# Kernel tuning notes

Hardware: AMD Instinct MI355X
Metric: run time of the kernel (lower is better)

Reference implementation:

```python
import math
import jax, jax.numpy as jnp
from jax import lax

D_MODEL = 1024
BATCH = 1
SEQ = 16384
DEPTH = 1
DEC_BATCH = 8
DEC_SEQ = 32
PAST_LEN = 1024

CHUNK = 64
BAND_PREV = 8
BAND = (BAND_PREV + 1) * CHUNK
REL_CLIP = 128
H_A = 8
HD_A = 64
H_B = 4
HD_B = 64
ROT_DIM = HD_B // 4
ROPE_THETA = 500000.0
N_MEM = 256
H_M = 4
HD_M = D_MODEL // H_M
D_FF = 2816
CONV_W = 3
Q_BLOCK = 128
LN_EPS = 1e-5
DEEPNORM_ALPHA = (2.0 * DEPTH) ** 0.25
DEEPNORM_BETA = (8.0 * DEPTH) ** -0.25
A_WIDTH = H_A * HD_A
B_WIDTH = H_B * 2 * HD_B
MIX_WIDTH = A_WIDTH + B_WIDTH
QKV_DIM = 3 * A_WIDTH + 3 * B_WIDTH


def layer_norm(x, g, b):
    xf = x.astype(jnp.float32)
    mu = jnp.mean(xf, -1, keepdims=True)
    var = jnp.mean(jnp.square(xf - mu), -1, keepdims=True)
    return ((xf - mu) * lax.rsqrt(var + LN_EPS) * g.astype(jnp.float32) + b.astype(jnp.float32)).astype(x.dtype)


def partial_rope(x, pos):
    half = ROT_DIM // 2
    inv = ROPE_THETA ** (-jnp.arange(0, ROT_DIM, 2, dtype=jnp.float32) / ROT_DIM)
    ang = pos.astype(jnp.float32)[:, None] * inv[None, :]
    shp = (1, pos.shape[0]) + (1,) * (x.ndim - 3) + (half,)
    cos, sin = jnp.cos(ang).reshape(shp), jnp.sin(ang).reshape(shp)
    xr = x[..., :ROT_DIM].astype(jnp.float32)
    x1, x2 = xr[..., :half], xr[..., half:]
    rot = jnp.concatenate([x1 * cos - x2 * sin, x2 * cos + x1 * sin], -1)
    return jnp.concatenate([rot.astype(x.dtype), x[..., ROT_DIM:]], -1)


def project_groups(h, w_qkv, pos):
    B, S, _ = h.shape
    z = h @ w_qkv
    qa, ka, va, qb, kb, vb = jnp.split(z, [A_WIDTH, 2 * A_WIDTH, 3 * A_WIDTH, 3 * A_WIDTH + B_WIDTH, 3 * A_WIDTH + 2 * B_WIDTH], axis=-1)
    qa = qa.reshape(B, S, H_A, HD_A)
    ka = ka.reshape(B, S, H_A, HD_A)
    va = va.reshape(B, S, H_A, HD_A)
    qb = partial_rope(qb.reshape(B, S, H_B, 2, HD_B), pos)
    kb = partial_rope(kb.reshape(B, S, H_B, 2, HD_B), pos)
    vb = vb.reshape(B, S, H_B, 2 * HD_B)
    return qa, ka, va, qb, kb, vb


def rel_bias_lookup(rel_bias, rel):
    return rel_bias[:, jnp.clip(rel, -REL_CLIP, REL_CLIP) + REL_CLIP].astype(jnp.float32)


def chunk_band_attn_prompt(q, k, v, rel_bias):
    B, S, H, D = q.shape
    nc = S // CHUNK
    qc = q.reshape(B, nc, CHUNK, H, D)
    pad = ((0, 0), (BAND_PREV * CHUNK, 0), (0, 0), (0, 0))
    kp = jnp.pad(k, pad).reshape(B, nc + BAND_PREV, CHUNK, H, D)
    vp = jnp.pad(v, pad).reshape(B, nc + BAND_PREV, CHUNK, H, D)
    idx = jnp.arange(nc)[:, None] + jnp.arange(BAND_PREV + 1)[None, :]
    kb = kp[:, idx].reshape(B, nc, BAND, H, D)
    vb = vp[:, idx].reshape(B, nc, BAND, H, D)
    s = jnp.einsum('bcqhd,bckhd->bhcqk', qc, kb, preferred_element_type=jnp.float32) * (D ** -0.5)
    koff = jnp.arange(BAND) - BAND_PREV * CHUNK
    rel = jnp.arange(CHUNK)[:, None] - koff[None, :]
    s = s + rel_bias_lookup(rel_bias, rel)[None, :, None]
    valid = (jnp.arange(nc)[:, None] * CHUNK + koff[None, :]) >= 0
    s = jnp.where(valid[None, None, :, None, :], s, -jnp.inf)
    p = jax.nn.softmax(s, axis=-1)
    o = jnp.einsum('bhcqk,bckhd->bcqhd', p, vb.astype(jnp.float32))
    return o.reshape(B, S, H, D).astype(q.dtype)


def chunk_band_attn_sample(q, k_new, v_new, k_past, v_past, rel_bias):
    P, T, D = k_past.shape[1], q.shape[1], q.shape[-1]
    k = jnp.concatenate([k_past, k_new], 1)
    v = jnp.concatenate([v_past, v_new], 1)
    s = jnp.einsum('bqhd,bkhd->bhqk', q, k, preferred_element_type=jnp.float32) * (D ** -0.5)
    koff = jnp.concatenate([jnp.arange(P) - P, jnp.arange(T)])
    rel = jnp.arange(T)[:, None] - koff[None, :]
    s = s + rel_bias_lookup(rel_bias, rel)[None]
    p = jax.nn.softmax(s, axis=-1)
    return jnp.einsum('bhqk,bkhd->bqhd', p, v.astype(jnp.float32)).astype(q.dtype)


def diff_attn_block(q, k, v, q_chunk, k_chunk, lam, lam_init, subln_g):
    s = jnp.einsum('bqhmd,bkhmd->bmhqk', q, k, preferred_element_type=jnp.float32) * (HD_B ** -0.5)
    vis = k_chunk[None, :] <= q_chunk[:, None]
    s = jnp.where(vis, s, -jnp.inf)
    p = jax.nn.softmax(s, axis=-1)
    a = p[:, 0] - lam * p[:, 1]
    o = jnp.einsum('bhqk,bkhe->bqhe', a, v.astype(jnp.float32))
    o = o * lax.rsqrt(jnp.mean(o * o, -1, keepdims=True) + LN_EPS) * subln_g.astype(jnp.float32) * (1.0 - lam_init)
    return o.astype(v.dtype)


def diff_attn_prompt(q, k, v, lam, lam_init, subln_g):
    B, S = q.shape[:2]
    nb = S // Q_BLOCK
    chunk_id = jnp.arange(S) // CHUNK
    qs = jnp.moveaxis(q.reshape(B, nb, Q_BLOCK, H_B, 2, HD_B), 1, 0)
    qc = chunk_id.reshape(nb, Q_BLOCK)
    o = lax.map(lambda a: diff_attn_block(a[0], k, v, a[1], chunk_id, lam, lam_init, subln_g), (qs, qc))
    return jnp.moveaxis(o, 0, 1).reshape(B, S, H_B, 2 * HD_B)


def diff_attn_sample(q, k_new, v_new, k_past, v_past, lam, lam_init, subln_g):
    P, T = k_past.shape[1], q.shape[1]
    k = jnp.concatenate([k_past, k_new], 1)
    v = jnp.concatenate([v_past, v_new], 1)
    k_chunk = jnp.concatenate([jnp.arange(P), P + jnp.arange(T)]) // CHUNK
    q_chunk = (P + jnp.arange(T)) // CHUNK
    return diff_attn_block(q, k, v, q_chunk, k_chunk, lam, lam_init, subln_g)


def merge_groups(oa, ob, w_o):
    B, S = oa.shape[:2]
    return jnp.concatenate([oa.reshape(B, S, A_WIDTH), ob.reshape(B, S, B_WIDTH)], -1) @ w_o


def mem_kv(mem, w_mk, w_mv):
    B = mem.shape[0]
    return (mem @ w_mk).reshape(B, N_MEM, H_M, HD_M), (mem @ w_mv).reshape(B, N_MEM, H_M, HD_M)


def mem_attn(x, mk, mv, w_mq, w_mo):
    B, S, _ = x.shape
    q = (x @ w_mq).reshape(B, S, H_M, HD_M)
    s = jnp.einsum('bqhd,bkhd->bhqk', q, mk, preferred_element_type=jnp.float32) * (HD_M ** -0.5)
    p = jax.nn.softmax(s, axis=-1)
    o = jnp.einsum('bhqk,bkhd->bqhd', p, mv.astype(jnp.float32)).astype(x.dtype)
    return o.reshape(B, S, D_MODEL) @ w_mo


def conv_ffn(x, conv_past, w_up, conv_w, conv_b, w_down):
    S = x.shape[1]
    u = jnp.concatenate([conv_past, x @ w_up], 1)
    c = sum(u[:, j:j + S] * conv_w[j] for j in range(CONV_W)) + conv_b
    gate, val = jnp.split(c, 2, axis=-1)
    return (jax.nn.silu(gate) * val) @ w_down, u[:, -(CONV_W - 1):]


def layer_tail(x, mix, mk, mv, conv_past, ln1_g, ln1_b, w_mq, w_mo, ln2_g, ln2_b, w_up, conv_w, conv_b, w_down, ln3_g, ln3_b):
    x = layer_norm(DEEPNORM_ALPHA * x + mix, ln1_g, ln1_b)
    x = layer_norm(DEEPNORM_ALPHA * x + mem_attn(x, mk, mv, w_mq, w_mo), ln2_g, ln2_b)
    f, conv_new = conv_ffn(x, conv_past, w_up, conv_w, conv_b, w_down)
    x = layer_norm(DEEPNORM_ALPHA * x + f, ln3_g, ln3_b)
    return x, conv_new


def setup_inputs(seed: int = 0) -> dict:
    key = jax.random.key(seed)
    ks = jax.random.split(key, 40)
    a_cache = min(BAND_PREV * CHUNK, PAST_LEN)
    n = lambda i, shape, scale=1.0: jax.random.normal(ks[i], shape, jnp.float32) * scale
    L = DEPTH
    return {
        "x_prompt": n(0, (BATCH, SEQ, D_MODEL)),
        "x_sample": n(1, (DEC_BATCH, DEC_SEQ, D_MODEL)),
        "mem_prompt": n(2, (BATCH, N_MEM, D_MODEL)),
        "cache_a_k": n(3, (L, DEC_BATCH, a_cache, H_A, HD_A)),
        "cache_a_v": n(4, (L, DEC_BATCH, a_cache, H_A, HD_A)),
        "cache_b_k": n(5, (L, DEC_BATCH, PAST_LEN, H_B, 2, HD_B)),
        "cache_b_v": n(6, (L, DEC_BATCH, PAST_LEN, H_B, 2 * HD_B)),
        "cache_mem_k": n(7, (L, DEC_BATCH, N_MEM, H_M, HD_M)),
        "cache_mem_v": n(8, (L, DEC_BATCH, N_MEM, H_M, HD_M)),
        "state_conv": n(9, (L, DEC_BATCH, CONV_W - 1, 2 * D_FF)),
        "w_qkv": n(10, (L, D_MODEL, QKV_DIM), D_MODEL ** -0.5),
        "rel_bias": n(11, (L, H_A, 2 * REL_CLIP + 1), 0.2),
        "lambda_q1": n(12, (L, HD_B), 0.1),
        "lambda_k1": n(13, (L, HD_B), 0.1),
        "lambda_q2": n(14, (L, HD_B), 0.1),
        "lambda_k2": n(15, (L, HD_B), 0.1),
        "subln_g": 1.0 + n(16, (L, 2 * HD_B), 0.02),
        "w_o": n(17, (L, MIX_WIDTH, D_MODEL), MIX_WIDTH ** -0.5 * DEEPNORM_BETA),
        "ln1_g": 1.0 + n(18, (L, D_MODEL), 0.02),
        "ln1_b": n(19, (L, D_MODEL), 0.02),
        "w_mq": n(20, (L, D_MODEL, D_MODEL), D_MODEL ** -0.5),
        "w_mk": n(21, (L, D_MODEL, D_MODEL), D_MODEL ** -0.5),
        "w_mv": n(22, (L, D_MODEL, D_MODEL), D_MODEL ** -0.5),
        "w_mo": n(23, (L, D_MODEL, D_MODEL), D_MODEL ** -0.5 * DEEPNORM_BETA),
        "ln2_g": 1.0 + n(24, (L, D_MODEL), 0.02),
        "ln2_b": n(25, (L, D_MODEL), 0.02),
        "w_up": n(26, (L, D_MODEL, 2 * D_FF), D_MODEL ** -0.5),
        "conv_w": n(27, (L, CONV_W, 2 * D_FF), CONV_W ** -0.5),
        "conv_b": n(28, (L, 2 * D_FF), 0.02),
        "w_down": n(29, (L, D_FF, D_MODEL), D_FF ** -0.5 * DEEPNORM_BETA),
        "ln3_g": 1.0 + n(30, (L, D_MODEL), 0.02),
        "ln3_b": n(31, (L, D_MODEL), 0.02),
    }


def reference(x_prompt, x_sample, mem_prompt, cache_a_k, cache_a_v, cache_b_k, cache_b_v, cache_mem_k, cache_mem_v, state_conv,
              w_qkv, rel_bias, lambda_q1, lambda_k1, lambda_q2, lambda_k2, subln_g, w_o, ln1_g, ln1_b,
              w_mq, w_mk, w_mv, w_mo, ln2_g, ln2_b, w_up, conv_w, conv_b, w_down, ln3_g, ln3_b):
    xp, xs = x_prompt, x_sample
    B, S = xp.shape[:2]
    Bd, T = xs.shape[:2]
    P = cache_b_k.shape[2]
    pos_p = jnp.arange(S)
    pos_s = P + jnp.arange(T)
    keep = min(BAND_PREV * CHUNK, S)
    akp, avp, bkp, bvp, mkp, mvp, cvp = [], [], [], [], [], [], []
    aks, avs, bks, bvs, cvs = [], [], [], [], []
    for l in range(DEPTH):
        lam_init = 0.8 - 0.6 * math.exp(-0.3 * l)
        lam = (jnp.exp(jnp.sum(lambda_q1[l].astype(jnp.float32) * lambda_k1[l].astype(jnp.float32)))
               - jnp.exp(jnp.sum(lambda_q2[l].astype(jnp.float32) * lambda_k2[l].astype(jnp.float32))) + lam_init)
        tail = (ln1_g[l], ln1_b[l], w_mq[l], w_mo[l], ln2_g[l], ln2_b[l], w_up[l], conv_w[l], conv_b[l], w_down[l], ln3_g[l], ln3_b[l])
        qa, ka, va, qb, kb, vb = project_groups(xp, w_qkv[l], pos_p)
        oa = chunk_band_attn_prompt(qa, ka, va, rel_bias[l])
        ob = diff_attn_prompt(qb, kb, vb, lam, lam_init, subln_g[l])
# ... rest of the reference not shown
```

## Files before the change

### kernel.hip

```cpp
#include <hip/hip_runtime.h>
#include <cstdio>
#include <cstdint>

#define LAS __attribute__((address_space(3)))
#define GAS __attribute__((address_space(1)))
typedef unsigned short bf16_t;
typedef short bf16x8 __attribute__((ext_vector_type(8)));
typedef short s16x4 __attribute__((ext_vector_type(4)));
typedef float f32x2 __attribute__((ext_vector_type(2)));
typedef float f32x4 __attribute__((ext_vector_type(4)));
typedef float f32x16 __attribute__((ext_vector_type(16)));
typedef unsigned u32x2 __attribute__((ext_vector_type(2)));
typedef unsigned u32x4 __attribute__((ext_vector_type(4)));
typedef __bf16 bf16x2_t __attribute__((ext_vector_type(2)));

constexpr int DM = 1024, SEQ = 16384, NSAMP = 256, MROWS = SEQ + NSAMP;
constexpr int NQKV = 3072, DFF = 2816, DFF2 = 5632;
constexpr float LN_EPS = 1e-5f;
constexpr float ALPHA = 1.189207115002721f;
constexpr float LOG2E = 1.4426950408889634f;
constexpr float C2 = 0.125f * LOG2E;
constexpr float C2M = 0.0625f * LOG2E;
constexpr size_t OFF_Y = 0, OFF_AKP = 17039360, OFF_AVP = 17301504, OFF_BKP = 17563648, OFF_BVP = 25952256, OFF_MKP = 34340864, OFF_MVP = 34603008,
                 OFF_CVP = 34865152, OFF_AKS = 34876416, OFF_AVS = 35007488, OFF_BKS = 35138560, OFF_BVS = 35269632, OFF_CVS = 35400704;
constexpr size_t MiB = 1u << 20;
constexpr size_t WS_CTL = 0, CTL_ZERO_BYTES = 1 * MiB;
constexpr size_t WS_ROPE = 1 * MiB, WS_BT = 2 * MiB, WS_LAM = 2 * MiB + 32768;
constexpr size_t WS_WQKV = 3 * MiB, WS_WO = 9 * MiB, WS_WMQ = 11 * MiB, WS_WMKV = 13 * MiB, WS_WMO = 17 * MiB, WS_WUP = 19 * MiB, WS_WDN = 30 * MiB;
constexpr size_t WS_MEMB = 36 * MiB, WS_MKB = 36 * MiB + 512 * 1024, WS_MVB = 37 * MiB;
constexpr size_t WS_KAS = 38 * MiB, WS_VAS = 42 * MiB + 512 * 1024, WS_KBS = 47 * MiB, WS_VBS = 55 * MiB + 512 * 1024, WS_MKS = 64 * MiB, WS_MVS = 68 * MiB;
constexpr size_t WS_QKVB = 72 * MiB, WS_XB = 170 * MiB, WS_OD = 170 * MiB, WS_MIXA = 203 * MiB, WS_X1B = 203 * MiB, WS_X2B = 203 * MiB + 4096;
constexpr size_t WS_QM = 72 * MiB, WS_OM = 105 * MiB, WS_H = 72 * MiB;
constexpr size_t WS_SQKV = 236 * MiB, WS_SMIXA = 238 * MiB, WS_SOD = 238 * MiB + 512 * 1024, WS_SX1B = 239 * MiB, WS_SX2B = 239 * MiB + 512 * 1024, WS_SQM = 240 * MiB, WS_SOM = 240 * MiB + 512 * 1024, WS_SH = 241 * MiB;
constexpr int CW_TEAM = 8192;
constexpr int TEAM_S = 24, TEAM_J0 = 29;

__device__ __forceinline__ unsigned cvtpk(float lo, float hi) { f32x2 v = {lo, hi}; bf16x2_t b = __builtin_convertvector(v, bf16x2_t); return __builtin_bit_cast(unsigned, b); }
__device__ __forceinline__ bf16_t f2bf(float f) { return (bf16_t)(cvtpk(f, 0.f) & 0xffffu); }

namespace pg8 {
constexpr int BM = 256, BK = 64, HALF = 128, HTB = HALF * BK * 2, STAGE_BYTES = 8 * HTB, NXCD = 8, WGM = 8;
__host__ __device__ __forceinline__ int lds_byte(int r, int c) { const int st = (r >> 4) * 2 + (c >> 5), rr = r & 15, cc = c & 31, ob = rr * 64 + cc * 2; return st * 1024 + (ob ^ (((ob >> 9) & 1) << 5)); }
__host__ __device__ __forceinline__ void stage_rc(int b, int& R, int& C) { const int st = b / 1024, sb = b % 1024, swz = sb ^ (((sb >> 9) & 1) << 5); R = (st >> 1) * 16 + swz / 64; C = (st & 1) * 32 + (swz % 64) / 2; }
__host__ __device__ __forceinline__ int perm32(int rho) { const int n = rho >> 4, i = rho & 15; return 8 * (i >> 2) + 4 * n + (i & 3); }
struct Unit { int pm, pn; };
struct Gemm { const bf16_t* A; const bf16_t* Bt; int lda, ldb, K; };
struct StaticOrder {
    int nM, nN, nwg, G, c, pm0;
    __host__ __device__ void init(int nM_, int nN_, int G_, int c_, int pm0_ = 0) { nM = nM_; nN = nN_; nwg = nM * nN; G = G_; c = c_; pm0 = pm0_; }
    __host__ __device__ bool next(int i, Unit& u) const {
        const long L = (long)i * G + c; if (L >= nwg) return false;
        int wgid = (int)L; { const int q = nwg / NXCD, r = nwg % NXCD, xcd = wgid % NXCD, off = wgid / NXCD; wgid = (xcd < r ? xcd * (q + 1) : r * (q + 1) + (xcd - r) * q) + off; }
        const int nig = WGM * nN, gid = wgid / nig, fm = gid * WGM, gsz = (nM - fm) < WGM ? (nM - fm) : WGM;
        u.pm = pm0 + fm + ((wgid % nig) % gsz); u.pn = (wgid % nig) / gsz; return true;
    }
};
template <class Epi, int AMODE, bool ALIGN_EPI, bool SP2>
__device__ __forceinline__ void gemm_phase(LAS unsigned char* lds, const Gemm g, const StaticOrder& S, const Epi& E) {
    const int tid = threadIdx.x, wid = __builtin_amdgcn_readfirstlane(tid >> 6), lane = tid & 63, wr = wid >> 2, wc = wid & 3, fr = lane & 15, fq = lane >> 4;
    const int K = g.K, nt = K / BK;
    unsigned voffA[2], voffB[2];
#pragma unroll
    for (int i = 0; i < 2; ++i) { int R, C; stage_rc(tid * 16 + i * 8192, R, C); const int Rb = Epi::PERM ? ((R & ~31) + perm32(R & 31)) : R;
        const int Ra = (AMODE == 1) ? (62 * (R >> 6) + (R & 63)) : R;
        voffA[i] = (unsigned)(Ra * g.lda + C) * 2u; voffB[i] = (unsigned)(Rb * g.ldb + C) * 2u; }
    const size_t kstep = (size_t)(BK * 2);
    const size_t hstepA = (size_t)((AMODE == 1) ? 124 : 128) * g.lda * 2, hstepB = (size_t)HALF * g.ldb * 2;
    const unsigned ldsw = (unsigned)wid * 1024u;
    const int aoff = lds_byte(wr * 64 + fr, fq * 8), boff = lds_byte(wc * 32 + fr, fq * 8);
#define PG8_TILEA(pm) ((const char*)g.A + (ptrdiff_t)((AMODE == 1) ? (248 * (pm) - 2) : (256 * (pm))) * g.lda * 2)
#define PG8_TILEB(pn) ((const char*)g.Bt + (size_t)(256 * (pn)) * g.ldb * 2)
#define PG8_SA(b, h) (((b) * 2 + (h)) * HTB)
#define PG8_SB(b, h) ((4 + (b) * 2 + (h)) * HTB)
#define PG8_STAGE(bufoff, gbase, voff) do { _Pragma("unroll") for (int _i = 0; _i < 2; ++_i) \
        __builtin_amdgcn_global_load_lds((const unsigned*)((const char*)(gbase) + (voff)[_i]), (LAS unsigned*)(lds + (bufoff) + ldsw + _i * 8192), 16, 0, 0); } while (0)
#define PG8_LDA(dst, b, h) do { _Pragma("unroll") for (int m = 0; m < 4; ++m) _Pragma("unroll") for (int k = 0; k < 2; ++k) dst[m][k] = *(const LAS bf16x8*)(lds + PG8_SA(b, h) + aoff + m * 2048 + k * 1024); } while (0)
#define PG8_LDB(dst, b, h) do { _Pragma("unroll") for (int n = 0; n < 2; ++n) _Pragma("unroll") for (int k = 0; k < 2; ++k) dst[n][k] = *(const LAS bf16x8*)(lds + PG8_SB(b, h) + boff + n * 2048 + k * 1024); } while (0)
#define PG8_MMA(ai, bj, At, Bt) do { __builtin_amdgcn_s_setprio(1); _Pragma("unroll") for (int m = 0; m < 4; ++m) _Pragma("unroll") for (int n = 0; n < 2; ++n) _Pragma("unroll") for (int k = 0; k < 2; ++k) \
        acc[ai][bj][m][n] = __builtin_amdgcn_mfma_f32_16x16x32_bf16(Bt[n][k], At[m][k], acc[ai][bj][m][n], 0, 0, 0); __builtin_amdgcn_s_setprio(0); } while (0)
#define PG8_WAIT_V(n) asm volatile("s_waitcnt vmcnt(" #n ")" ::: "memory")
#define PG8_WAIT_L(n) asm volatile("s_waitcnt lgkmcnt(" #n ")" ::: "memory")
#define PG8_BAR __builtin_amdgcn_s_barrier()
// ... 120 lines not shown
                    }
                    float* fo = nullptr;
                    if (region == 1 || region == 2) {
                        if (pm == 64) fo = out + (region == 1 ? OFF_AKS : OFF_AVS) + (size_t)(grow - SEQ) * 512 + cr;
                        else if (grow >= SEQ - 512) fo = out + (region == 1 ? OFF_AKP : OFF_AVP) + (size_t)(grow - (SEQ - 512)) * 512 + cr;
                    } else if (region == 4 || region == 5) {
                        if (pm == 64) fo = out + (region == 4 ? OFF_BKS : OFF_BVS) + (size_t)(grow - SEQ) * 512 + cr;
                        else fo = out + (region == 4 ? OFF_BKP : OFF_BVP) + (size_t)grow * 512 + cr;
                    }
                    if (fo) { *(f32x4*)fo = v0; *(f32x4*)(fo + 4) = v1; }
                    u32x4 w; w.x = cvtpk(v0[0] * sc, v0[1] * sc); w.y = cvtpk(v0[2] * sc, v0[3] * sc); w.z = cvtpk(v1[0] * sc, v1[1] * sc); w.w = cvtpk(v1[2] * sc, v1[3] * sc);
                    *(u32x4*)(qkvb + (size_t)grow * NQKV + c8) = w;
                    if (pm == 64) { const int b = (grow - SEQ) >> 5, t = (grow - SEQ) & 31;
                        if (region == 1) *(u32x4*)(kas + ((size_t)(b * 544 + 512 + t)) * 512 + cr) = w;
                        else if (region == 2) *(u32x4*)(vas + ((size_t)(b * 544 + 512 + t)) * 512 + cr) = w;
                        else if (region == 4) *(u32x4*)(kbs + ((size_t)(b * 1056 + 1024 + t)) * 512 + cr) = w;
                        else if (region == 5) *(u32x4*)(vbs + ((size_t)(b * 1056 + 1024 + t)) * 512 + cr) = w; }
                }
            }
    }
};
struct EpiMemKV {
    static constexpr bool PERM = true;
    float* out; bf16_t *mkb, *mvb;
    __device__ __forceinline__ void operator()(const f32x4 (&acc)[2][2][4][2], const Unit& u, int wr, int wc, int fr, int fq) const {
        const bool isv = u.pn >= 4;
        float* fb = out + (isv ? OFF_MVP : OFF_MKP); bf16_t* bb = isv ? mvb : mkb;
#pragma unroll
        for (int ai = 0; ai < 2; ++ai)
#pragma unroll
            for (int m = 0; m < 4; ++m) { const int lr = ai * 128 + wr * 64 + m * 16 + fr;
#pragma unroll
                for (int bj = 0; bj < 2; ++bj) { const f32x4 v0 = acc[ai][bj][m][0], v1 = acc[ai][bj][m][1];
                    const int c8 = (u.pn & 3) * 256 + bj * 128 + wc * 32 + fq * 8;
                    *(f32x4*)(fb + (size_t)lr * 1024 + c8) = v0; *(f32x4*)(fb + (size_t)lr * 1024 + c8 + 4) = v1;
                    u32x4 w; w.x = cvtpk(v0[0], v0[1]); w.y = cvtpk(v0[2], v0[3]); w.z = cvtpk(v1[0], v1[1]); w.w = cvtpk(v1[2], v1[3]);
                    *(u32x4*)(bb + (size_t)lr * 1024 + c8) = w; } }
    }
};
struct EpiResid {
    static constexpr bool PERM = false;
    const float* base0; const float* base1; float* out;
    __device__ __forceinline__ void operator()(const f32x4 (&acc)[2][2][4][2], const Unit& u, int wr, int wc, int fr, int fq) const {
#pragma unroll
        for (int ai = 0; ai < 2; ++ai)
#pragma unroll
            for (int m = 0; m < 4; ++m) { const int grow = u.pm * 256 + ai * 128 + wr * 64 + m * 16 + fr;
                const float* bp = (u.pm < 64) ? base0 + (size_t)grow * DM : base1 + (size_t)(grow - SEQ) * DM; float* op = out + (size_t)grow * DM;
#pragma unroll
                for (int bj = 0; bj < 2; ++bj)
#pragma unroll
                    for (int n = 0; n < 2; ++n) { const int col = u.pn * 256 + bj * 128 + wc * 32 + n * 16 + fq * 4;
                        const f32x4 b = *(const f32x4*)(bp + col); *(f32x4*)(op + col) = b * ALPHA + acc[ai][bj][m][n]; } }
    }
};
struct EpiBf16S {
    static constexpr bool PERM = true;
    bf16_t* O; int ldc; float scale;
    __device__ __forceinline__ void operator()(const f32x4 (&acc)[2][2][4][2], const Unit& u, int wr, int wc, int fr, int fq) const {
#pragma unroll
// ... 425 lines not shown
        u32x4 o; o.x = cvtpk(s[0 * 33], s[1 * 33]); o.y = cvtpk(s[2 * 33], s[3 * 33]); o.z = cvtpk(s[4 * 33], s[5 * 33]); o.w = cvtpk(s[6 * 33], s[7 * 33]);
        *(u32x4*)(WT + (size_t)(orow0 + n) * K + k0 + 8 * c) = o; }
    LDS_WAIT(); asm volatile("" ::: "memory");
}
__device__ __forceinline__ void sincos_d(double a, double& s, double& c) {
    const double k = __builtin_rint(a * 0.63661977236758134308);
    double r = __builtin_fma(-k, 1.57079632679489655800e+00, a); r = __builtin_fma(-k, 6.12323399573676603587e-17, r);
    const double r2 = r * r;
    double sp = -7.6471637318198164759e-13; sp = sp * r2 + 1.6059043836821614599e-10; sp = sp * r2 - 2.5052108385441718775e-08; sp = sp * r2 + 2.7557319223985890653e-06;
    sp = sp * r2 - 1.9841269841269841270e-04; sp = sp * r2 + 8.3333333333333333333e-03; sp = sp * r2 - 1.6666666666666666667e-01; const double sr = r + r * r2 * sp;
    double cp = 4.7794773323873852974e-14; cp = cp * r2 - 1.1470745597729724714e-11; cp = cp * r2 + 2.0876756987868098979e-09; cp = cp * r2 - 2.7557319223985890653e-07;
    cp = cp * r2 + 2.4801587301587301587e-05; cp = cp * r2 - 1.3888888888888888889e-03; cp = cp * r2 + 4.1666666666666666667e-02; cp = cp * r2 - 0.5; const double cr = 1.0 + r2 * cp;
    const int q = ((int)k) & 3;
    s = (q == 0) ? sr : (q == 1) ? cr : (q == 2) ? -sr : -cr;
    c = (q == 0) ? cr : (q == 1) ? -sr : (q == 2) ? -cr : sr;
}

struct Args { const float* in[32]; float* out; unsigned char* ws; int ph_lo, ph_hi, li, pad; };

__global__ void __launch_bounds__(NWAVES * 64, 2) mk_fwd(Args args) {
    extern __shared__ __attribute__((aligned(16))) unsigned char lds_raw[];
    LAS unsigned char* lds = (LAS unsigned char*)lds_raw;
    volatile LAS unsigned* MISC = (volatile LAS unsigned*)(lds + MISC_OFF);
    const int tid = threadIdx.x, lane = tid & 63, wave = __builtin_amdgcn_readfirstlane(tid >> 6);
    const int G = gridDim.x, bx = blockIdx.x;
    const int gw = bx * NWAVES + wave, NGW = G * NWAVES;
    unsigned char* ws = args.ws; float* out = args.out;
    gu32* ctl = (gu32*)(ws + WS_CTL);
    for (int u = tid; u < (LDS_BYTES - LDSCTL_OFF) / 4; u += NWAVES * 64) ((LAS unsigned*)(lds + LDSCTL_OFF))[u] = 0u;
    __syncthreads();
    XcdBarrier bar; bar.bar = (unsigned*)(ctl + CW_BAR); bar.x = 0; bar.st = nullptr;
    if (N_LAUNCHES == 1) bar = xcd_barrier_post((unsigned*)(ctl + CW_BAR), MISC + 8);
#define GRID_BAR() do { if (N_LAUNCHES == 1) xcd_barrier(bar); } while (0)
    const int lo = args.ph_lo, hi_ph = args.ph_hi;
#define IN(k) (lo <= (k) && (k) < hi_ph)
#define SEAM(k) do { if (IN(k) && IN((k) + 1)) GRID_BAR(); } while (0)

    const float* x_prompt = args.in[0]; const float* x_sample = args.in[1]; const float* mem_prompt = args.in[2];
#define Wqkv_t ((bf16_t*)(ws + WS_WQKV))
#define Wo_t ((bf16_t*)(ws + WS_WO))
#define Wmq_t ((bf16_t*)(ws + WS_WMQ))
#define Wmkv_t ((bf16_t*)(ws + WS_WMKV))
#define Wmo_t ((bf16_t*)(ws + WS_WMO))
#define Wup_t ((bf16_t*)(ws + WS_WUP))
#define Wdn_t ((bf16_t*)(ws + WS_WDN))
#define MEMB ((bf16_t*)(ws + WS_MEMB))
#define MKB ((bf16_t*)(ws + WS_MKB))
#define MVB ((bf16_t*)(ws + WS_MVB))
#define KAS ((bf16_t*)(ws + WS_KAS))
#define VAS ((bf16_t*)(ws + WS_VAS))
#define KBS ((bf16_t*)(ws + WS_KBS))
#define VBS ((bf16_t*)(ws + WS_VBS))
// ... 19 lines not shown
            _Pragma("unroll") for (int j = 0; j < 4; ++j) { v[j] = xr[64 * j]; s += (v[j][0] + v[j][1]) + (v[j][2] + v[j][3]); } \
            const float mean = wave_sum(s) * (1.f / DM); float s2 = 0.f; \
            _Pragma("unroll") for (int j = 0; j < 4; ++j) { v[j] = v[j] - mean; s2 += (v[j][0] * v[j][0] + v[j][1] * v[j][1]) + (v[j][2] * v[j][2] + v[j][3] * v[j][3]); } \
            const float rstd = 1.f / sqrtf(wave_sum(s2) * (1.f / DM) + LN_EPS); \
            _Pragma("unroll") for (int j = 0; j < 4; ++j) { const f32x4 gg = *((const f32x4*)(gp) + lane + 64 * j), bb = *((const f32x4*)(bp) + lane + 64 * j); \
                const f32x4 y = v[j] * rstd * gg + bb; xr[64 * j] = y; \
                if (XO) { u32x2 w; w.x = cvtpk(y[0], y[1]); w.y = cvtpk(y[2], y[3]); *((u32x2*)((bf16_t*)(XO) + (size_t)m * DM) + lane + 64 * j) = w; } } \
        } } while (0)
#define COMBINE_ROWS(ODp, MXp, r0, r1, w_, nw_) do { \
        const float lam = LAMP[0]; const int h = lane >> 4, d0 = (lane & 15) * 8; \
        const f32x4 g0 = *(const f32x4*)(args.in[16] + d0), g1 = *(const f32x4*)(args.in[16] + d0 + 4); \
        for (int m = (r0) + (w_); m < (r1); m += (nw_)) { \
            const u32x4 a = *(const u32x4*)((ODp) + (size_t)m * DM + h * 256 + d0), b = *(const u32x4*)((ODp) + (size_t)m * DM + h * 256 + 128 + d0); \
            float o[8]; float ss = 0.f; \
            _Pragma("unroll") for (int j = 0; j < 4; ++j) { const unsigned ua = a[j], ub = b[j]; \
                o[2 * j] = __uint_as_float(ua << 16) - lam * __uint_as_float(ub << 16); o[2 * j + 1] = __uint_as_float(ua & 0xffff0000u) - lam * __uint_as_float(ub & 0xffff0000u); \
                ss += o[2 * j] * o[2 * j] + o[2 * j + 1] * o[2 * j + 1]; } \
            ss += __shfl_xor(ss, 1); ss += __shfl_xor(ss, 2); ss += __shfl_xor(ss, 4); ss += __shfl_xor(ss, 8); \
            const float rn = 0.8f / sqrtf(ss * (1.f / 128.f) + LN_EPS); \
            u32x4 w; w.x = cvtpk(o[0] * rn * g0[0], o[1] * rn * g0[1]); w.y = cvtpk(o[2] * rn * g0[2], o[3] * rn * g0[3]); w.z = cvtpk(o[4] * rn * g1[0], o[5] * rn * g1[1]); w.w = cvtpk(o[6] * rn * g1[2], o[7] * rn * g1[3]); \
            *(u32x4*)((MXp) + (size_t)m * DM + 512 + h * 128 + d0) = w; \
        } } while (0)
    if (IN(0)) REP(0) {
        LAS float* scr = (LAS float*)(lds + wave * 16384);
        {
            constexpr int I_QKV = 16 * 96, I_SQ = 16 * 32, I_UP = 16 * 176, I_DN = 44 * 32;
            constexpr int NITEMS = I_QKV + 5 * I_SQ + I_UP + I_DN;
            for (int it = gw; it < NITEMS; it += NGW) {
                int r = it;
                if (r < I_QKV) { const int kb = r / 96, nb = r % 96; p0_transpose_item(args.in[10], 1024, 3072, Wqkv_t, kb * 64, nb * 32, nb * 32, scr, lane); continue; } r -= I_QKV;
                if (r < I_SQ) { const int kb = r / 32, nb = r % 32; p0_transpose_item(args.in[17], 1024, 1024, Wo_t, kb * 64, nb * 32, nb * 32, scr, lane); continue; } r -= I_SQ;
                if (r < I_SQ) { const int kb = r / 32, nb = r % 32; p0_transpose_item(args.in[20], 1024, 1024, Wmq_t, kb * 64, nb * 32, nb * 32, scr, lane); continue; } r -= I_SQ;
                if (r < I_SQ) { const int kb = r / 32, nb = r % 32; p0_transpose_item(args.in[21], 1024, 1024, Wmkv_t, kb * 64, nb * 32, nb * 32, scr, lane); continue; } r -= I_SQ;
                if (r < I_SQ) { const int kb = r / 32, nb = r % 32; p0_transpose_item(args.in[22], 1024, 1024, Wmkv_t, kb * 64, nb * 32, 1024 + nb * 32, scr, lane); continue; } r -= I_SQ;
                if (r < I_SQ) { const int kb = r / 32, nb = r % 32; p0_transpose_item(args.in[23], 1024, 1024, Wmo_t, kb * 64, nb * 32, nb * 32, scr, lane); continue; } r -= I_SQ;
                if (r < I_UP) { const int kb = r / 176, nb = r % 176, n0 = nb * 32, bj = n0 / DFF, f = n0 % DFF; p0_transpose_item(args.in[26], 1024, DFF2, Wup_t, kb * 64, n0, 256 * (f / 128) + 128 * bj + (f % 128), scr, lane); continue; } r -= I_UP;
                { const int kb = r / 32, nb = r % 32; p0_transpose_item(args.in[29], DFF, 1024, Wdn_t, kb * 64, nb * 32, nb * 32, scr, lane); }
            }
        }
        for (int m = gw; m < MROWS + 256; m += NGW) {
            const float* src = (m < SEQ) ? x_prompt + (size_t)m * DM : (m < MROWS) ? x_sample + (size_t)(m - SEQ) * DM : mem_prompt + (size_t)(m - MROWS) * DM;
            bf16_t* dst = (m < MROWS) ? XB + (size_t)m * DM : MEMB + (size_t)(m - MROWS) * DM;
#pragma unroll
            for (int j = 0; j < 4; ++j) { const f32x4 v = *((const f32x4*)src + lane + 64 * j); u32x2 w; w.x = cvtpk(v[0], v[1]); w.y = cvtpk(v[2], v[3]); *((u32x2*)dst + lane + 64 * j) = w; }
        }
        {
// ... 8 lines not shown
                w.x = cvtpk(v[0], v[1]); w.y = cvtpk(v[2], v[3]); *(u32x2*)(VBS + (size_t)b * 1056 * 512 + (size_t)rem * 4) = w; }
            for (int i = gt; i < 8 * 256 * 256; i += NT) {
                const f32x4 a = *((const f32x4*)args.in[7] + i), v = *((const f32x4*)args.in[8] + i); u32x2 w;
                w.x = cvtpk(a[0], a[1]); w.y = cvtpk(a[2], a[3]); *(u32x2*)(MKS + (size_t)i * 4) = w;
                w.x = cvtpk(v[0], v[1]); w.y = cvtpk(v[2], v[3]); *(u32x2*)(MVS + (size_t)i * 4) = w; }
            for (int i = gt; i < SEQ * 8; i += NT) { const int pos = i >> 3, j = i & 7;
                const double inv = (j == 0) ? 1.0 : (j == 1) ? 0.19392274474868576 : (j == 2) ? 0.03760603093086393 : (j == 3) ? 0.007292664737217109 : (j == 4) ? 0.001414213562373095 :
                                   (j == 5) ? 0.0002742481756762073 : (j == 6) ? 5.318295896944988e-05 : 1.031338537721246e-05;
                double s, c; sincos_d((double)pos * inv, s, c); ROPE[(size_t)pos * 16 + j] = (float)c; ROPE[(size_t)pos * 16 + 8 + j] = (float)s; }
            for (int i = gt; i < 8 * 640; i += NT) { const int h = i / 640, rel = (i % 640) - 63; const int cl = rel < -128 ? -128 : (rel > 128 ? 128 : rel);
                BT[i] = args.in[11][h * 257 + cl + 128] * LOG2E; }
            if (gt == 0) { float s1 = 0.f, s2 = 0.f; for (int d = 0; d < 64; ++d) { s1 += args.in[12][d] * args.in[13][d]; s2 += args.in[14][d] * args.in[15][d]; }
                LAMP[0] = expf(s1) - expf(s2) + 0.2f; }
        }
    }
    SEAM(0);
    if (IN(1)) REP(1) {
        pg8::Gemm g{XB, Wqkv_t, DM, DM, DM}; pg8::StaticOrder S; S.init(64, 12, G, bx);
        pg8::EpiQKV E{QKVB, out, ROPE, KAS, VAS, KBS, VBS};
        pg8::gemm_phase<pg8::EpiQKV, 0, true, true>(lds, g, S, E);
    }
    SEAM(1);
    if (IN(2)) {
      const int xcd = bx & 7, jx = bx >> 3;
      if (jx < TEAM_J0) {
        LAS unsigned char* wl = lds + wave * 8192;
        REP(2) {
            for (int k = 0; k < 5; ++k) {
                const int i = (k & 1) ? (k + 1) * TEAM_J0 - 1 - jx : k * TEAM_J0 + jx;
                if (i >= 128) break;
                const int qb = 63 - (i >> 1), vh = i & 1, hm = xcd;
                attn_body::attn_unit<8>(qb, (const bf16_t*)(ws + WS_QKVB) + 1536 + hm * 64, (const bf16_t*)(ws + WS_QKVB) + 2048 + hm * 64, (const bf16_t*)(ws + WS_QKVB) + 2560 + (hm >> 1) * 128 + vh * 64, NQKV,
                                        (bf16_t*)(ws + WS_OD) + hm * 128 + vh * 64, DM, (char*)lds_raw);
            }
            __syncthreads();
        }
        const int agw = (xcd * TEAM_J0 + jx) * NWAVES + wave, ANW = 8 * TEAM_J0 * NWAVES;
        REP(20) for (int u = agw; u < 4096; u += ANW) {
            const int qblk = u >> 3, h = u & 7, c = qblk >> 1, klo = (64 * c - 512) < 0 ? 0 : (64 * c - 512), nk = 64 * c + 64 - klo;
            gsa_wave<64, true>(QKVB + (size_t)(qblk * 32) * NQKV + h * 64, NQKV, QKVB + (size_t)klo * NQKV + 512 + h * 64, NQKV, QKVB + (size_t)klo * NQKV + 1024 + h * 64, NQKV, nk,
                               BT + h * 640, qblk * 32 - klo + 63, MIXA + (size_t)(qblk * 32) * DM + h * 64, DM, wl, lane);
        }
      } else {
        const int ts = (jx - TEAM_J0) * 8 + xcd, tgw = ts * NWAVES + wave, TNW = TEAM_S * NWAVES;
        unsigned tb = 0;
#define TEAM_BAR() do { ++tb; team_barrier((unsigned*)(ctl + CW_TEAM), (unsigned)TEAM_S * tb); } while (0)
        LAS unsigned char* wl = lds + wave * 8192;
        bf16_t* SQKV = (bf16_t*)(ws + WS_SQKV); bf16_t* SMIXA = (bf16_t*)(ws + WS_SMIXA); bf16_t* SOD = (bf16_t*)(ws + WS_SOD);
        { pg8::Gemm g{XB, Wqkv_t, DM, DM, DM}; pg8::StaticOrder S; S.init(1, 12, TEAM_S, ts, 64);
          pg8::EpiQKV E{SQKV - (size_t)SEQ * NQKV, out, ROPE, KAS, VAS, KBS, VBS};
          pg8::gemm_phase<pg8::EpiQKV, 0, true, true>(lds, g, S, E); }
        { pg8::Gemm g{MEMB, Wmkv_t, DM, DM, DM}; pg8::StaticOrder S; S.init(1, 8, TEAM_S, (ts + TEAM_S - 12) % TEAM_S);
          pg8::EpiMemKV E{out, MKB, MVB};
          pg8::gemm_phase<pg8::EpiMemKV, 0, true, true>(lds, g, S, E); }
        TEAM_BAR();
        for (int u = tgw; u < 192; u += TNW) {
            if (u < 64) { const int b = u >> 3, h = u & 7;
                gsa_wave<64, true>(SQKV + (size_t)(b * 32) * NQKV + h * 64, NQKV, KAS + (size_t)b * 544 * 512 + h * 64, 512, VAS + (size_t)b * 544 * 512 + h * 64, 512, 544,
                                   BT + h * 640, 512 + 63, SMIXA + (size_t)(b * 32) * DM + h * 64, DM, wl, lane);
            } else { const int v = u - 64, b = v >> 4, hmv = v & 15, hm = hmv >> 1, vh = hmv & 1;
                gsa_wave<64, false>(SQKV + (size_t)(b * 32) * NQKV + 1536 + hm * 64, NQKV, KBS + (size_t)b * 1056 * 512 + hm * 64, 512, VBS + (size_t)b * 1056 * 512 + (hm >> 1) * 128 + vh * 64, 512, 1056,
                                    nullptr, 0, SOD + (size_t)(b * 32) * DM + hm * 128 + vh * 64, DM, wl, lane);
            }
        }
        TEAM_BAR();
        COMBINE_ROWS(SOD, SMIXA, 0, NSAMP, tgw, TNW);
        TEAM_BAR();
        { pg8::Gemm g{SMIXA - (size_t)SEQ * DM, Wo_t, DM, DM, DM}; pg8::StaticOrder S; S.init(1, 4, TEAM_S, ts, 64);
          pg8::EpiResid E{x_prompt, x_sample, R};
          pg8::gemm_phase<pg8::EpiResid, 0, true, true>(lds, g, S, E); }
        TEAM_BAR();
        LN_PASS(args.in[18], args.in[19], (bf16_t*)(ws + WS_SX1B) - (size_t)SEQ * DM, SEQ, MROWS, tgw, TNW);
        TEAM_BAR();
        { pg8::Gemm g{(bf16_t*)(ws + WS_SX1B) - (size_t)SEQ * DM, Wmq_t, DM, DM, DM}; pg8::StaticOrder S; S.init(1, 4, TEAM_S, ts, 64);
          pg8::EpiBf16S E{(bf16_t*)(ws + WS_SQM) - (size_t)SEQ * DM, DM, C2M};
          pg8::gemm_phase<pg8::EpiBf16S, 0, true, true>(lds, g, S, E); }
// ... 1 lines not shown
        for (int u = tgw; u < 128; u += TNW) { const int b = u >> 4, h = (u >> 2) & 3, vc = u & 3;
            gsa_wave<256, false>((bf16_t*)(ws + WS_SQM) + (size_t)(b * 32) * DM + h * 256, DM, MKS + (size_t)b * 256 * 1024 + h * 256, DM, MVS + (size_t)b * 256 * 1024 + h * 256 + vc * 64, DM, 256, nullptr, 0,
                                 (bf16_t*)(ws + WS_SOM) + (size_t)(b * 32) * DM + h * 256 + vc * 64, DM, wl, lane); }
        TEAM_BAR();
        { pg8::Gemm g{(bf16_t*)(ws + WS_SOM) - (size_t)SEQ * DM, Wmo_t, DM, DM, DM}; pg8::StaticOrder S; S.init(1, 4, TEAM_S, ts, 64);
          pg8::EpiResid E{R, R + (size_t)SEQ * DM, R};
          pg8::gemm_phase<pg8::EpiResid, 0, true, true>(lds, g, S, E); }
        TEAM_BAR();
        LN_PASS(args.in[24], args.in[25], (bf16_t*)(ws + WS_SX2B) - (size_t)SEQ * DM, SEQ, MROWS, tgw, TNW);
        TEAM_BAR();
        { pg8::Gemm g{(bf16_t*)(ws + WS_SX2B), Wup_t, DM, DM, DM}; pg8::StaticOrder S; S.init(1, 22, TEAM_S, ts);
          pg8::EpiUpConv<true> E{(bf16_t*)(ws + WS_SH) - (size_t)SEQ * DFF, args.in[27], args.in[28], args.in[9], out + OFF_CVP, out + OFF_CVS};
          pg8::gemm_phase<pg8::EpiUpConv<true>, 0, true, true>(lds, g, S, E); }
        TEAM_BAR();
        { pg8::Gemm g{(bf16_t*)(ws + WS_SH) - (size_t)SEQ * DFF, Wdn_t, DFF, DFF, DFF}; pg8::StaticOrder S; S.init(1, 4, TEAM_S, ts, 64);
          pg8::EpiResid E{R, R + (size_t)SEQ * DM, R};
          pg8::gemm_phase<pg8::EpiResid, 0, true, true>(lds, g, S, E); }
        TEAM_BAR();
        LN_PASS(args.in[30], args.in[31], (bf16_t*)nullptr, SEQ, MROWS, tgw, TNW);
#undef TEAM_BAR
      }
    }
    SEAM(2);
    if (IN(3)) REP(3) { COMBINE_ROWS(OD, MIXA, 0, SEQ, gw, NGW); }
    SEAM(3);
    if (IN(4)) REP(4) {
        pg8::Gemm g{MIXA, Wo_t, DM, DM, DM}; pg8::StaticOrder S; S.init(64, 4, G, bx);
        pg8::EpiResid E{x_prompt, x_sample, R};
        pg8::gemm_phase<pg8::EpiResid, 0, true, true>(lds, g, S, E);
    }
    SEAM(4);
    if (IN(5)) { LN_PASS(args.in[18], args.in[19], X1B, 0, SEQ, gw, NGW); }
    SEAM(5);
    if (IN(6)) REP(6) {
        pg8::Gemm g{X1B, Wmq_t, DM, DM, DM}; pg8::StaticOrder S; S.init(64, 4, G, bx);
        pg8::EpiBf16S E{QM, DM, C2M};
        pg8::gemm_phase<pg8::EpiBf16S, 0, true, true>(lds, g, S, E);
    }
    SEAM(6);
    if (IN(7)) REP(7) {
        LAS unsigned char* wl = lds + wave * 8192;
        for (int u = gw; u < 512 * 16; u += NGW) {
            const int qblk = u >> 4, h = (u >> 2) & 3, vc = u & 3;
            gsa_wave<256, false>(QM + (size_t)(qblk * 32) * DM + h * 256, DM, MKB + h * 256, DM, MVB + h * 256 + vc * 64, DM, 256, nullptr, 0, OM + (size_t)(qblk * 32) * DM + h * 256 + vc * 64, DM, wl, lane);
        }
    }
    SEAM(7);
    if (IN(8)) {
        pg8::Gemm g{OM, Wmo_t, DM, DM, DM}; pg8::StaticOrder S; S.init(64, 4, G, bx);
        pg8::EpiResid E{R, R + (size_t)SEQ * DM, R};
        pg8::gemm_phase<pg8::EpiResid, 0, true, true>(lds, g, S, E);
    }
    SEAM(8);
    if (IN(9)) {
        if (bx == 0) { for (int i = tid; i < 1024; i += NWAVES * 64) ((unsigned*)(ws + WS_X2B - 4096))[i] = 0u; }
        LN_PASS(args.in[24], args.in[25], X2B, 0, SEQ, gw, NGW);
    }
    SEAM(9);
    if (IN(10)) REP(10) {
        { pg8::Gemm g{X2B, Wup_t, DM, DM, DM}; pg8::StaticOrder S; S.init(67, 22, G, bx);
          pg8::EpiUpConv<false> E{HB, args.in[27], args.in[28], args.in[9], out + OFF_CVP, out + OFF_CVS};
          pg8::gemm_phase<pg8::EpiUpConv<false>, 1, true, true>(lds, g, S, E); }
    }
    SEAM(10);
    if (IN(11)) {
        pg8::Gemm g{HB, Wdn_t, DFF, DFF, DFF}; pg8::StaticOrder S; S.init(64, 4, G, bx);
        pg8::EpiResid E{R, R + (size_t)SEQ * DM, R};
        pg8::gemm_phase<pg8::EpiResid, 0, true, true>(lds, g, S, E);
    }
    SEAM(11);
    if (IN(12)) { LN_PASS(args.in[30], args.in[31], (bf16_t*)nullptr, 0, SEQ, gw, NGW); }
#undef IN
#undef SEAM
}

extern "C" void kernel_launch(void* const* d_in, const int* in_sizes, int n_in, void* d_out, int out_size, void* d_ws, size_t ws_size, hipStream_t stream) {
    static int grid = 0;
    if (grid == 0) {
        int dev = 0, cus = 0;
        if (hipGetDevice(&dev) != hipSuccess || hipDeviceGetAttribute(&cus, hipDeviceAttributeMultiprocessorCount, dev) != hipSuccess) { fprintf(stderr, "kernel_launch: device query failed\n"); grid = -1; return; }
        if (hipFuncSetAttribute((const void*)mk_fwd, hipFuncAttributeMaxDynamicSharedMemorySize, LDS_BYTES) != hipSuccess) { fprintf(stderr, "kernel_launch: hipFuncSetAttribute failed\n"); grid = -1; return; }
        int per_cu = 0;
        if (hipOccupancyMaxActiveBlocksPerMultiprocessor(&per_cu, (const void*)mk_fwd, NWAVES * 64, LDS_BYTES) != hipSuccess || per_cu < 1) fprintf(stderr, "kernel_launch: occupancy query reports %d\n", per_cu);
        (void)hipGetLastError();
        grid = cus;
        fprintf(stderr, "kernel_launch: grid %d, ws %zu, n_in %d, out %d\n", grid, ws_size, n_in, out_size);
    }
    if (grid < 0) return;
    (void)hipMemsetAsync((char*)d_ws + WS_CTL, 0, CTL_ZERO_BYTES, stream);
    Args a{};
    for (int i = 0; i < 32; ++i) a.in[i] = (const float*)d_in[i];
    a.out = (float*)d_out; a.ws = (unsigned char*)d_ws;
    if (N_LAUNCHES == 1) { a.ph_lo = 0; a.ph_hi = NPHASE; a.li = 0; hipLaunchKernelGGL(mk_fwd, dim3(grid), dim3(NWAVES * 64), LDS_BYTES, stream, a); }
    else for (int li = 0; li < NPHASE; ++li) { a.ph_lo = li; a.ph_hi = li + 1; a.li = li; hipLaunchKernelGGL(mk_fwd, dim3(grid), dim3(NWAVES * 64), LDS_BYTES, stream, a); }
// ... 2 lines not shown
```

Before: 1.592 ms.

## Fuse memory cross-attention into Q-projection phase using GEMM tiles with softmax epilogue

Replaces the separate per-wave memory cross-attention phase with work done inside the Q-projection phase. Each block that computes a QM tile then runs a QK^T GEMM with a row-softmax epilogue, writing probabilities to workspace, followed by a P·V GEMM against a transposed V copy. The transposed V copy is emitted by the mem-KV epilogue. This removes one grid-wide seam and moves the attention onto the tiled MFMA GEMM path. In exchange it adds an extra round trip of P through global memory, uncoalesced scalar transposed writes, and extra LDS barriers. It also relies on a block seeing its own QM tile without a grid sync. Thread-id setup is also reworked with asm barriers to reduce register pressure.

```diff
diff --git a/kernel.hip b/kernel.hip
--- a/kernel.hip
+++ b/kernel.hip
@@ -32,6 +32,7 @@
 constexpr size_t WS_QKVB = 72 * MiB, WS_XB = 170 * MiB, WS_OD = 170 * MiB, WS_MIXA = 203 * MiB, WS_X1B = 203 * MiB, WS_X2B = 203 * MiB + 4096;
 constexpr size_t WS_QM = 72 * MiB, WS_OM = 105 * MiB, WS_H = 72 * MiB;
 constexpr size_t WS_SQKV = 236 * MiB, WS_SMIXA = 238 * MiB, WS_SOD = 238 * MiB + 512 * 1024, WS_SX1B = 239 * MiB, WS_SX2B = 239 * MiB + 512 * 1024, WS_SQM = 240 * MiB, WS_SOM = 240 * MiB + 512 * 1024, WS_SH = 241 * MiB;
+constexpr size_t WS_MVT = 37 * MiB + 512 * 1024, WS_PM = 138 * MiB;
 constexpr int CW_TEAM = 8192;
 constexpr int TEAM_S = 24, TEAM_J0 = 29;
 
@@ -47,8 +48,8 @@
 struct Gemm { const bf16_t* A; const bf16_t* Bt; int lda, ldb, K; };
 struct StaticOrder {
     int nM, nN, nwg, G, c, pm0;
-    __host__ __device__ void init(int nM_, int nN_, int G_, int c_, int pm0_ = 0) { nM = nM_; nN = nN_; nwg = nM * nN; G = G_; c = c_; pm0 = pm0_; }
-    __host__ __device__ bool next(int i, Unit& u) const {
+    __host__ __device__ __forceinline__ void init(int nM_, int nN_, int G_, int c_, int pm0_ = 0) { nM = nM_; nN = nN_; nwg = nM * nN; G = G_; c = c_; pm0 = pm0_; }
+    __host__ __device__ __forceinline__ bool next(int i, Unit& u) const {
         const long L = (long)i * G + c; if (L >= nwg) return false;
         int wgid = (int)L; { const int q = nwg / NXCD, r = nwg % NXCD, xcd = wgid % NXCD, off = wgid / NXCD; wgid = (xcd < r ? xcd * (q + 1) : r * (q + 1) + (xcd - r) * q) + off; }
         const int nig = WGM * nN, gid = wgid / nig, fm = gid * WGM, gsz = (nM - fm) < WGM ? (nM - fm) : WGM;
@@ -57,7 +58,8 @@
 };
 template <class Epi, int AMODE, bool ALIGN_EPI, bool SP2>
 __device__ __forceinline__ void gemm_phase(LAS unsigned char* lds, const Gemm g, const StaticOrder& S, const Epi& E) {
-    const int tid = threadIdx.x, wid = __builtin_amdgcn_readfirstlane(tid >> 6), lane = tid & 63, wr = wid >> 2, wc = wid & 3, fr = lane & 15, fq = lane >> 4;
+    int tid_ = threadIdx.x; asm volatile("" : "+v"(tid_));
+    const int tid = tid_, wid = __builtin_amdgcn_readfirstlane(tid >> 6), lane = tid & 63, wr = wid >> 2, wc = wid & 3, fr = lane & 15, fq = lane >> 4;
     const int K = g.K, nt = K / BK;
     unsigned voffA[2], voffB[2];
 #pragma unroll
@@ -224,7 +226,7 @@
 };
 struct EpiMemKV {
     static constexpr bool PERM = true;
-    float* out; bf16_t *mkb, *mvb;
+    float* out; bf16_t *mkb, *mvb, *mvt;
     __device__ __forceinline__ void operator()(const f32x4 (&acc)[2][2][4][2], const Unit& u, int wr, int wc, int fr, int fq) const {
         const bool isv = u.pn >= 4;
         float* fb = out + (isv ? OFF_MVP : OFF_MKP); bf16_t* bb = isv ? mvb : mkb;
@@ -237,7 +239,54 @@
                     const int c8 = (u.pn & 3) * 256 + bj * 128 + wc * 32 + fq * 8;
                     *(f32x4*)(fb + (size_t)lr * 1024 + c8) = v0; *(f32x4*)(fb + (size_t)lr * 1024 + c8 + 4) = v1;
                     u32x4 w; w.x = cvtpk(v0[0], v0[1]); w.y = cvtpk(v0[2], v0[3]); w.z = cvtpk(v1[0], v1[1]); w.w = cvtpk(v1[2], v1[3]);
-                    *(u32x4*)(bb + (size_t)lr * 1024 + c8) = w; } }
+                    *(u32x4*)(bb + (size_t)lr * 1024 + c8) = w;
+                    if (isv) {
+#pragma unroll
+                        for (int j = 0; j < 4; ++j) { mvt[(size_t)(c8 + j) * 256 + lr] = f2bf(v0[j]); mvt[(size_t)(c8 + 4 + j) * 256 + lr] = f2bf(v1[j]); } }
+                } }
+    }
+};
+struct EpiSoftmax {
+    static constexpr bool PERM = true;
+    bf16_t* P; int ldp; LAS unsigned char* xl;
+    __device__ __forceinline__ void operator()(f32x4 (&acc)[2][2][4][2], const Unit& u, int wr, int wc, int fr, int fq) const {
+        LAS float* MX = (LAS float*)xl; LAS float* SM = MX + 1024;
+#pragma unroll
+        for (int ai = 0; ai < 2; ++ai)
+#pragma unroll
+            for (int m = 0; m < 4; ++m) { float v = -INFINITY;
+#pragma unroll
+                for (int bj = 0; bj < 2; ++bj)
+#pragma unroll
+                    for (int n = 0; n < 2; ++n) { const f32x4 x = acc[ai][bj][m][n]; v = fmaxf(v, fmaxf(fmaxf(x[0], x[1]), fmaxf(x[2], x[3]))); }
+                v = fmaxf(v, __shfl_xor(v, 16)); v = fmaxf(v, __shfl_xor(v, 32));
+                if (fq == 0) MX[(ai * 128 + wr * 64 + m * 16 + fr) * 4 + wc] = v; }
+        asm volatile("s_waitcnt lgkmcnt(0)" ::: "memory"); __builtin_amdgcn_s_barrier(); asm volatile("" ::: "memory");
+#pragma unroll
+        for (int ai = 0; ai < 2; ++ai)
+#pragma unroll
+            for (int m = 0; m < 4; ++m) { const int row = ai * 128 + wr * 64 + m * 16 + fr; const f32x4 t = *(const LAS f32x4*)(MX + row * 4);
+                const float M = fmaxf(fmaxf(t[0], t[1]), fmaxf(t[2], t[3])); float s = 0.f;
+#pragma unroll
+                for (int bj = 0; bj < 2; ++bj)
+#pragma unroll
+                    for (int n = 0; n < 2; ++n) { f32x4 x = acc[ai][bj][m][n];
+#pragma unroll
+                        for (int j = 0; j < 4; ++j) { x[j] = __builtin_amdgcn_exp2f(x[j] - M); s += x[j]; }
+                        acc[ai][bj][m][n] = x; }
+                s += __shfl_xor(s, 16); s += __shfl_xor(s, 32);
+                if (fq == 0) SM[row * 4 + wc] = s; }
+        asm volatile("s_waitcnt lgkmcnt(0)" ::: "memory"); __builtin_amdgcn_s_barrier(); asm volatile("" ::: "memory");
+#pragma unroll
+        for (int ai = 0; ai < 2; ++ai)
+#pragma unroll
+            for (int m = 0; m < 4; ++m) { const int row = ai * 128 + wr * 64 + m * 16 + fr, grow = u.pm * 256 + row; const f32x4 t = *(const LAS f32x4*)(SM + row * 4);
+                const float inv = 1.f / ((t[0] + t[1]) + (t[2] + t[3]));
+#pragma unroll
+                for (int bj = 0; bj < 2; ++bj) { const f32x4 v0 = acc[ai][bj][m][0] * inv, v1 = acc[ai][bj][m][1] * inv;
+                    u32x4 w; w.x = cvtpk(v0[0], v0[1]); w.y = cvtpk(v0[2], v0[3]); w.z = cvtpk(v1[0], v1[1]); w.w = cvtpk(v1[2], v1[3]);
+                    *(u32x4*)(P + (size_t)grow * ldp + bj * 128 + wc * 32 + fq * 8) = w; } }
+        asm volatile("s_waitcnt lgkmcnt(0)" ::: "memory"); __builtin_amdgcn_s_barrier(); asm volatile("" ::: "memory");
     }
 };
 struct EpiResid {
@@ -709,12 +758,13 @@
     extern __shared__ __attribute__((aligned(16))) unsigned char lds_raw[];
     LAS unsigned char* lds = (LAS unsigned char*)lds_raw;
     volatile LAS unsigned* MISC = (volatile LAS unsigned*)(lds + MISC_OFF);
-    const int tid = threadIdx.x, lane = tid & 63, wave = __builtin_amdgcn_readfirstlane(tid >> 6);
+    const int wave = __builtin_amdgcn_readfirstlane(threadIdx.x >> 6);
+#define PHASE_IDS() int tid = threadIdx.x; asm volatile("" : "+v"(tid)); const int lane = tid & 63; (void)lane
     const int G = gridDim.x, bx = blockIdx.x;
     const int gw = bx * NWAVES + wave, NGW = G * NWAVES;
     unsigned char* ws = args.ws; float* out = args.out;
     gu32* ctl = (gu32*)(ws + WS_CTL);
-    for (int u = tid; u < (LDS_BYTES - LDSCTL_OFF) / 4; u += NWAVES * 64) ((LAS unsigned*)(lds + LDSCTL_OFF))[u] = 0u;
+    for (int u = threadIdx.x; u < (LDS_BYTES - LDSCTL_OFF) / 4; u += NWAVES * 64) ((LAS unsigned*)(lds + LDSCTL_OFF))[u] = 0u;
     __syncthreads();
     XcdBarrier bar; bar.bar = (unsigned*)(ctl + CW_BAR); bar.x = 0; bar.st = nullptr;
     if (N_LAUNCHES == 1) bar = xcd_barrier_post((unsigned*)(ctl + CW_BAR), MISC + 8);
@@ -780,6 +830,7 @@
             *(u32x4*)((MXp) + (size_t)m * DM + 512 + h * 128 + d0) = w; \
         } } while (0)
     if (IN(0)) REP(0) {
+        PHASE_IDS();
         LAS float* scr = (LAS float*)(lds + wave * 16384);
         {
             constexpr int I_QKV = 16 * 96, I_SQ = 16 * 32, I_UP = 16 * 176, I_DN = 44 * 32;
@@ -834,6 +885,7 @@
     }
     SEAM(1);
     if (IN(2)) {
+        PHASE_IDS();
       const int xcd = bx & 7, jx = bx >> 3;
       if (jx < TEAM_J0) {
         LAS unsigned char* wl = lds + wave * 8192;
@@ -863,7 +915,7 @@
           pg8::EpiQKV E{SQKV - (size_t)SEQ * NQKV, out, ROPE, KAS, VAS, KBS, VBS};
           pg8::gemm_phase<pg8::EpiQKV, 0, true, true>(lds, g, S, E); }
         { pg8::Gemm g{MEMB, Wmkv_t, DM, DM, DM}; pg8::StaticOrder S; S.init(1, 8, TEAM_S, (ts + TEAM_S - 12) % TEAM_S);
-          pg8::EpiMemKV E{out, MKB, MVB};
+          pg8::EpiMemKV E{out, MKB, MVB, (bf16_t*)(ws + WS_MVT)};
           pg8::gemm_phase<pg8::EpiMemKV, 0, true, true>(lds, g, S, E); }
         TEAM_BAR();
         for (int u = tgw; u < 192; u += TNW) {
@@ -911,7 +963,7 @@
       }
     }
     SEAM(2);
-    if (IN(3)) REP(3) { COMBINE_ROWS(OD, MIXA, 0, SEQ, gw, NGW); }
+    if (IN(3)) REP(3) { PHASE_IDS(); COMBINE_ROWS(OD, MIXA, 0, SEQ, gw, NGW); }
     SEAM(3);
     if (IN(4)) REP(4) {
         pg8::Gemm g{MIXA, Wo_t, DM, DM, DM}; pg8::StaticOrder S; S.init(64, 4, G, bx);
@@ -919,22 +971,21 @@
         pg8::gemm_phase<pg8::EpiResid, 0, true, true>(lds, g, S, E);
     }
     SEAM(4);
-    if (IN(5)) { LN_PASS(args.in[18], args.in[19], X1B, 0, SEQ, gw, NGW); }
+    if (IN(5)) { PHASE_IDS(); LN_PASS(args.in[18], args.in[19], X1B, 0, SEQ, gw, NGW); }
     SEAM(5);
     if (IN(6)) REP(6) {
-        pg8::Gemm g{X1B, Wmq_t, DM, DM, DM}; pg8::StaticOrder S; S.init(64, 4, G, bx);
-        pg8::EpiBf16S E{QM, DM, C2M};
-        pg8::gemm_phase<pg8::EpiBf16S, 0, true, true>(lds, g, S, E);
+        pg8::StaticOrder S; S.init(64, 4, G, bx); pg8::Unit mu;
+        if (S.next(0, mu)) {
+            { pg8::Gemm g{X1B, Wmq_t, DM, DM, DM}; pg8::EpiBf16S E{QM, DM, C2M};
+              pg8::gemm_phase<pg8::EpiBf16S, 0, true, true>(lds, g, S, E); }
+            const int h = mu.pn; pg8::StaticOrder S1; S1.init(1, 1, 1, 0, mu.pm);
+            { pg8::Gemm g{QM + h * 256, MKB + h * 256, DM, DM, 256}; pg8::EpiSoftmax E{(bf16_t*)(ws + WS_PM) + h * 256, DM, lds + RING_BYTES + 1024};
+              pg8::gemm_phase<pg8::EpiSoftmax, 0, true, true>(lds, g, S1, E); }
+            { pg8::Gemm g{(bf16_t*)(ws + WS_PM) + h * 256, (bf16_t*)(ws + WS_MVT) + (size_t)h * 256 * 256, DM, 256, 256}; pg8::EpiBf16S E{OM + h * 256, DM, 1.f};
+              pg8::gemm_phase<pg8::EpiBf16S, 0, true, true>(lds, g, S1, E); }
+        }
     }
     SEAM(6);
-    if (IN(7)) REP(7) {
-        LAS unsigned char* wl = lds + wave * 8192;
-        for (int u = gw; u < 512 * 16; u += NGW) {
-            const int qblk = u >> 4, h = (u >> 2) & 3, vc = u & 3;
-            gsa_wave<256, false>(QM + (size_t)(qblk * 32) * DM + h * 256, DM, MKB + h * 256, DM, MVB + h * 256 + vc * 64, DM, 256, nullptr, 0, OM + (size_t)(qblk * 32) * DM + h * 256 + vc * 64, DM, wl, lane);
-        }
-    }
-    SEAM(7);
     if (IN(8)) {
         pg8::Gemm g{OM, Wmo_t, DM, DM, DM}; pg8::StaticOrder S; S.init(64, 4, G, bx);
         pg8::EpiResid E{R, R + (size_t)SEQ * DM, R};
@@ -942,6 +993,7 @@
     }
     SEAM(8);
     if (IN(9)) {
+        PHASE_IDS();
         if (bx == 0) { for (int i = tid; i < 1024; i += NWAVES * 64) ((unsigned*)(ws + WS_X2B - 4096))[i] = 0u; }
         LN_PASS(args.in[24], args.in[25], X2B, 0, SEQ, gw, NGW);
     }
@@ -958,7 +1010,7 @@
         pg8::gemm_phase<pg8::EpiResid, 0, true, true>(lds, g, S, E);
     }
     SEAM(11);
-    if (IN(12)) { LN_PASS(args.in[30], args.in[31], (bf16_t*)nullptr, 0, SEQ, gw, NGW); }
+    if (IN(12)) { PHASE_IDS(); LN_PASS(args.in[30], args.in[31], (bf16_t*)nullptr, 0, SEQ, gw, NGW); }
 #undef IN
 #undef SEAM
 }
```

New measurement: 1.473 ms. -7.5%, faster.
